# Optimization experiments

Hardware: AMD Instinct MI355X
Metric: run time of the kernel (lower is better)

Reference implementation:

```python
import math
import jax
import jax.numpy as jnp
from jax import lax


D_MODEL = 1024
BATCH = 2
SEQ = 16384
DEPTH = 4

GRID_W = 64
CTX_LEN = 256
N_MIXERS = 3
D_FF = 4 * D_MODEL
NORM_EPS = 1e-6

DN_K_HEADS = 8
DN_V_HEADS = 16
DN_HEAD_K = 128
DN_HEAD_V = 128
DN_GROUP = DN_V_HEADS // DN_K_HEADS
DN_K_DIM = DN_K_HEADS * DN_HEAD_K
DN_V_DIM = DN_V_HEADS * DN_HEAD_V
DN_QKV_DIM = 2 * DN_K_DIM + DN_V_DIM
DN_IN_DIM = DN_QKV_DIM + DN_V_DIM + 4 * DN_V_HEADS
SHORT_CONV = 5
DN_CHUNK = 64

GLA_HEADS = 4
GLA_K_DIM = D_MODEL // 2
GLA_V_DIM = D_MODEL
GLA_HEAD_K = GLA_K_DIM // GLA_HEADS
GLA_HEAD_V = GLA_V_DIM // GLA_HEADS
GLA_GATE_RANK = 16
GLA_GATE_NORMALIZER = 16.0
GLA_IN_DIM = 2 * GLA_K_DIM + 2 * GLA_V_DIM + 2 * GLA_GATE_RANK
GLA_CHUNK = 64

ATTN_Q_HEADS = 8
ATTN_KV_HEADS = 2
ATTN_HEAD_DIM = 128
ATTN_GROUP = ATTN_Q_HEADS // ATTN_KV_HEADS
ATTN_Q_DIM = ATTN_Q_HEADS * ATTN_HEAD_DIM
ATTN_KV_DIM = ATTN_KV_HEADS * ATTN_HEAD_DIM
ATTN_IN_DIM = ATTN_Q_DIM + 2 * ATTN_KV_DIM
Q_BLOCK = 128
ROPE_THETA = 10000.0


F32 = jnp.float32


def rms_norm(x, g):
    xf = x.astype(F32)
    y = xf * lax.rsqrt(jnp.mean(xf * xf, axis=-1, keepdims=True) + NORM_EPS)
    return (y * g.astype(F32)).astype(x.dtype)


def l2_normalize(x):
    xf = x.astype(F32)
    return xf * lax.rsqrt(jnp.sum(xf * xf, axis=-1, keepdims=True) + NORM_EPS)


def modulate(h, shift, scale):
    return h * (1.0 + scale) + shift


def squared_relu_ffn(h, w1, w2):
    return jnp.square(jax.nn.relu(h @ w1)) @ w2


def short_conv(u, w):
    n = u.shape[1]
    pad = SHORT_CONV // 2
    up = jnp.pad(u, ((0, 0), (pad, pad), (0, 0)))
    out = up[:, 0:n] * w[:, 0]
    for tap in range(1, SHORT_CONV):
        out = out + up[:, tap:tap + n] * w[:, tap]
    return out


def to_chunks(t, chunk):
    b, h, n = t.shape[:3]
    t = t.reshape((b, h, n // chunk, chunk) + t.shape[3:])
    return jnp.moveaxis(t, 2, 0)


def from_chunks(t):
    t = jnp.moveaxis(t, 0, 2)
    b, h, nc, chunk = t.shape[:4]
    return t.reshape((b, h, nc * chunk) + t.shape[4:])


def time_flip(t):
    return jnp.flip(t, axis=2)


def identity(t):
    return t


def axial_rope_tables(n_rows):
    row = jnp.repeat(jnp.arange(n_rows), GRID_W).astype(F32)
    col = jnp.tile(jnp.arange(GRID_W), n_rows).astype(F32)
    axis_dim = ATTN_HEAD_DIM // 2
    inv_freq = jnp.power(ROPE_THETA, -jnp.arange(0, axis_dim, 2, dtype=F32) / axis_dim)
    ang_row = row[:, None] * inv_freq
    ang_col = col[:, None] * inv_freq
    return jnp.cos(ang_row), jnp.sin(ang_row), jnp.cos(ang_col), jnp.sin(ang_col)


def rotate_pairs(x, cos, sin):
    x1, x2 = jnp.split(x, 2, axis=-1)
    cs, sn = cos[:, None, :], sin[:, None, :]
    return jnp.concatenate([x1 * cs - x2 * sn, x1 * sn + x2 * cs], axis=-1)


def apply_axial_rope(x, tables):
    cos_r, sin_r, cos_c, sin_c = tables
    xf = x.astype(F32)
    half = ATTN_HEAD_DIM // 2
    y = jnp.concatenate([rotate_pairs(xf[..., :half], cos_r, sin_r),
                         rotate_pairs(xf[..., half:], cos_c, sin_c)], axis=-1)
    return y.astype(x.dtype)


def gated_delta_rule(q, k, v, g, beta, state):
    c = DN_CHUNK
    tri = jnp.tril(jnp.ones((c, c), dtype=bool))
    strict = jnp.tril(jnp.ones((c, c), dtype=bool), -1)
    eye = jnp.eye(c, dtype=F32)

    def step(s, xs):
        qc, kc, vc, gc, bc = xs
        qc = jnp.repeat(qc, DN_GROUP, axis=1)
        kc = jnp.repeat(kc, DN_GROUP, axis=1)
        gcum = jnp.cumsum(gc, axis=-1)
        decay = jnp.exp(jnp.where(tri, gcum[..., :, None] - gcum[..., None, :], -jnp.inf))
        kk = jnp.einsum('bhid,bhjd->bhij', kc, kc)
        m = jnp.where(strict, bc[..., :, None] * kk * decay, 0.0)
        rhs = jnp.concatenate([vc * bc[..., None], kc * (bc * jnp.exp(gcum))[..., None]], axis=-1)
        sol = lax.linalg.triangular_solve(eye + m, rhs, left_side=True, lower=True, unit_diagonal=True)
        u, w = sol[..., :DN_HEAD_V], sol[..., DN_HEAD_V:]
        v_new = u - jnp.einsum('bhid,bhdv->bhiv', w, s)
        a_qk = jnp.einsum('bhid,bhjd->bhij', qc, kc) * decay
        o = (jnp.einsum('bhid,bhdv->bhiv', qc * jnp.exp(gcum)[..., None], s)
             + jnp.einsum('bhij,bhjv->bhiv', a_qk, v_new))
        tail = jnp.exp(gcum[..., -1:] - gcum)
        s = (s * jnp.exp(gcum[..., -1])[..., None, None]
             + jnp.einsum('bhjd,bhjv->bhdv', kc * tail[..., None], v_new))
        return s, o

    xs = (to_chunks(q, c), to_chunks(k, c), to_chunks(v, c), to_chunks(g, c), to_chunks(beta, c))
    state, o = lax.scan(step, state, xs)
    return from_chunks(o), state


def gla_rule(q, k, v, gk, state):
    c = GLA_CHUNK
    tri = jnp.tril(jnp.ones((c, c), dtype=bool))[:, :, None]

    def step(s, xs):
        qc, kc, vc, gc = xs
        bcum = jnp.cumsum(gc, axis=-2)
        rel = jnp.exp(jnp.where(tri, bcum[..., :, None, :] - bcum[..., None, :, :], -jnp.inf))
        a_qk = jnp.einsum('bhid,bhjd,bhijd->bhij', qc, kc, rel)
        o = (jnp.einsum('bhij,bhjv->bhiv', a_qk, vc)
             + jnp.einsum('bhid,bhdv->bhiv', qc * jnp.exp(bcum), s))
        last = bcum[..., -1:, :]
        s = (s * jnp.exp(last[..., 0, :])[..., None]
             + jnp.einsum('bhjd,bhjv->bhdv', kc * jnp.exp(last - bcum), vc))
        return s, o

    xs = (to_chunks(q, c), to_chunks(k, c), to_chunks(v, c), to_chunks(gk, c))
    state, o = lax.scan(step, state, xs)
    return from_chunks(o), state


def deltanet_mixer(hx, hc, w_in, conv_w, a_log, dt_bias, norm_g, w_out, with_ctx_out):
    def project(h):
        bsz, n, _ = h.shape
        p = h @ w_in
        qkv = jax.nn.silu(short_conv(p[..., :DN_QKV_DIM], conv_w))
        z = p[..., DN_QKV_DIM:DN_QKV_DIM + DN_V_DIM]
        ab = p[..., DN_QKV_DIM + DN_V_DIM:].astype(F32)
        q = l2_normalize(qkv[..., :DN_K_DIM].reshape(bsz, n, DN_K_HEADS, DN_HEAD_K)) * DN_HEAD_K ** -0.5
        k = l2_normalize(qkv[..., DN_K_DIM:2 * DN_K_DIM].reshape(bsz, n, DN_K_HEADS, DN_HEAD_K))
        v = qkv[..., 2 * DN_K_DIM:].reshape(bsz, n, DN_V_HEADS, DN_HEAD_V).astype(F32)
        a = ab[..., :2 * DN_V_HEADS].reshape(bsz, n, 2, DN_V_HEADS)
        b = ab[..., 2 * DN_V_HEADS:].reshape(bsz, n, 2, DN_V_HEADS)
        g = -jnp.exp(a_log.astype(F32)) * jax.nn.softplus(a + dt_bias.astype(F32))
        beta = jax.nn.sigmoid(b)
        return (jnp.swapaxes(q, 1, 2), jnp.swapaxes(k, 1, 2), jnp.swapaxes(v, 1, 2),
                jnp.moveaxis(g, 1, -1), jnp.moveaxis(beta, 1, -1), z)

    qx, kx, vx, gx, bx, zx = project(hx)
    qc, kc, vc, gc, bc, zc = project(hc)
    bsz = hx.shape[0]
    out_x, out_c = [], []
    for d in range(2):
        flip = time_flip if d == 1 else identity
        state0 = jnp.zeros((bsz, DN_V_HEADS, DN_HEAD_K, DN_HEAD_V), F32)
        oc, state_c = gated_delta_rule(flip(qc), flip(kc), flip(vc), flip(gc[:, d]), flip(bc[:, d]), state0)
        ox, _ = gated_delta_rule(flip(qx), flip(kx), flip(vx), flip(gx[:, d]), flip(bx[:, d]), state_c)
        out_x.append(flip(ox))
        out_c.append(flip(oc))

    def readout(o, z):
        bsz_, n = z.shape[:2]
        o = rms_norm(jnp.swapaxes(o, 1, 2), norm_g)
        o = o * jax.nn.silu(z.reshape(bsz_, n, DN_V_HEADS, DN_HEAD_V).astype(F32))
        return o.reshape(bsz_, n, DN_V_DIM).astype(z.dtype) @ w_out

    yx = readout(out_x[0] + out_x[1], zx)
    yc = readout(out_c[0] + out_c[1], zc) if with_ctx_out else None
    return yx, yc


def gla_mixer(hx, hc, w_in, gate_w2, gate_b2, norm_g, w_out, with_ctx_out):
    def project(h):
        bsz, n, _ = h.shape
        p = h @ w_in
        q = p[..., :GLA_K_DIM].reshape(bsz, n, GLA_HEADS, GLA_HEAD_K).astype(F32) * GLA_HEAD_K ** -0.5
        k = p[..., GLA_K_DIM:2 * GLA_K_DIM].reshape(bsz, n, GLA_HEADS, GLA_HEAD_K).astype(F32)
        v = p[..., 2 * GLA_K_DIM:2 * GLA_K_DIM + GLA_V_DIM].reshape(bsz, n, GLA_HEADS, GLA_HEAD_V).astype(F32)
        gate = p[..., 2 * GLA_K_DIM + GLA_V_DIM:2 * GLA_K_DIM + 2 * GLA_V_DIM]
        low = p[..., 2 * GLA_K_DIM + 2 * GLA_V_DIM:].reshape(bsz, n, 2, GLA_GATE_RANK)
        logits = jnp.einsum('btdr,drk->btdk', low, gate_w2) + gate_b2
        gk = jax.nn.log_sigmoid(logits.astype(F32)) / GLA_GATE_NORMALIZER
        gk = gk.reshape(bsz, n, 2, GLA_HEADS, GLA_HEAD_K).transpose(0, 2, 3, 1, 4)
        return jnp.swapaxes(q, 1, 2), jnp.swapaxes(k, 1, 2), jnp.swapaxes(v, 1, 2), gk, gate

    qx, kx, vx, gx, zx = project(hx)
    qc, kc, vc, gc, zc = project(hc)
    bsz = hx.shape[0]
    out_x, out_c = [], []
    for d in range(2):
        flip = time_flip if d == 1 else identity
        state0 = jnp.zeros((bsz, GLA_HEADS, GLA_HEAD_K, GLA_HEAD_V), F32)
        oc, state_c = gla_rule(flip(qc), flip(kc), flip(vc), flip(gc[:, d]), state0)
        ox, _ = gla_rule(flip(qx), flip(kx), flip(vx), flip(gx[:, d]), state_c)
        out_x.append(flip(ox))
        out_c.append(flip(oc))

    def readout(o, z):
        bsz_, n = z.shape[:2]
        o = rms_norm(jnp.swapaxes(o, 1, 2), norm_g)
        o = o * jax.nn.silu(z.reshape(bsz_, n, GLA_HEADS, GLA_HEAD_V).astype(F32))
        return o.reshape(bsz_, n, GLA_V_DIM).astype(z.dtype) @ w_out

    yx = readout(out_x[0] + out_x[1], zx)
    yc = readout(out_c[0] + out_c[1], zc) if with_ctx_out else None
    return yx, yc


def attention_mixer(hx, hc, w_in, q_norm_g, k_norm_g, w_out, rope, with_ctx_out):
    def project(h):
        bsz, n, _ = h.shape
# ... rest of the reference not shown
```

## Files before the change

### kernel.hip

```cpp
#include <hip/hip_runtime.h>
#include <hip/hip_bf16.h>
#include <hip/hip_cooperative_groups.h>
#include <cstdio>
#include <cstdint>
namespace cg = cooperative_groups;
__device__ __forceinline__ int opaque_tid() { int t = threadIdx.x; asm volatile("" : "+v"(t)); return t; }
namespace pg8 {
#define PG8_LAS __attribute__((address_space(3)))
typedef unsigned short bf16_t;
typedef short bf16x8 __attribute__((ext_vector_type(8)));
typedef float f32x4 __attribute__((ext_vector_type(4)));
typedef unsigned u32x4 __attribute__((ext_vector_type(4)));
constexpr int BM = 256, BK = 64, HALF = 128, HTB = HALF * BK * 2  , STAGE_BYTES = 8 * HTB, NXCD = 8, WGM = 8;

__host__ __device__ __forceinline__ int lds_byte(int r, int c) { const int st = (r >> 4) * 2 + (c >> 5), rr = r & 15, cc = c & 31, ob = rr * 64 + cc * 2; return st * 1024 + (ob ^ (((ob >> 9) & 1) << 5)); }
__host__ __device__ __forceinline__ void stage_rc(int b, int& R, int& C) { const int st = b / 1024, sb = b % 1024, swz = sb ^ (((sb >> 9) & 1) << 5); R = (st >> 1) * 16 + swz / 64; C = (st & 1) * 32 + (swz % 64) / 2; }
__host__ __device__ __forceinline__ int perm32(int rho) { const int n = rho >> 4, i = rho & 15; return 8 * (i >> 2) + 4 * n + (i & 3); }

struct Unit { int pm, pn, k0, nt; };
struct Gemm { const bf16_t* A; const bf16_t* Bt; int M, N, K; };

struct StaticOrder {
    int nM, nN, nwg, G, c, ntf, NS, nMc;
    __host__ __device__ void init(int M, int N, int G_, int c_, int ntf_, int NS_ = 1, int nMc_ = 0) { nM = M / BM; nN = N / BM; nwg = nM * nN; G = G_; c = c_; ntf = ntf_; NS = NS_; nMc = nMc_; }
// ... 342 lines not shown
    pv_d0(o, vb0 + (int)SHM_V, pa0, pa1, pa2, pa3); partialSM(pA0, pA1, m_reg, mnA, alA);
    __syncthreads(); SWAIT(); SWRITE(1, SO);
    RESC(alA); __syncthreads();
  }
  SBAR(); qkt(pB0, pB1, (bf16*)((char*)K_lds + SHM_K), qr, r32, hi);
  finishSM(pA0, pA1, alA, l_reg, pa0, pa1, pa2, pa3); SBAR();
  pv_d0(o, vb0, pa0, pa1, pa2, pa3); partialSM(pB0, pB1, m_reg, mnB, alB);
  __syncthreads(); RESC(alB);
  finishSM(pB0, pB1, alB, l_reg, pa0, pa1, pa2, pa3); SBAR();
  pv_d0(o, vb0 + (int)SHM_V, pa0, pa1, pa2, pa3);
  if (hi == 0) li_l[r32] = l_reg; asm volatile("s_waitcnt lgkmcnt(0)" ::: "memory");
  float rli[16];
#pragma unroll
  for (int r = 0; r < 16; ++r) rli[r] = __builtin_amdgcn_rcpf(li_l[crow(r, hi)]);
  bf16* Ow = Ob + (long)(wid * QBLK) * LDO;
#pragma unroll
  for (int r = 0; r < 16; ++r) { int orow = crow(r, hi);
    for (int d0 = 0; d0 < 4; ++d0) Ow[(long)orow * LDO + d0 * 32 + r32] = __float2bfloat16(o[d0][r] * rli[r]); }
#undef SLOAD
#undef SWRITE
#undef SWAIT
#undef RESC
}

}
#define LAS __attribute__((address_space(3)))
typedef unsigned short bf16_t;
typedef short bf16x8 __attribute__((ext_vector_type(8)));
typedef short s16x4 __attribute__((ext_vector_type(4)));
typedef float f32x4 __attribute__((ext_vector_type(4)));
typedef float f32x16 __attribute__((ext_vector_type(16)));
typedef unsigned u32x4 __attribute__((ext_vector_type(4)));
typedef unsigned u32x2 __attribute__((ext_vector_type(2)));
using pg8::cvtpk_s; using pg8::bf_lo; using pg8::bf_hi; using pg8::silu_f;

constexpr int DM = 1024, SEQ = 16384, CTXL = 256, NLAT = 2 * SEQ, MROWS = NLAT + 2 * CTXL, DFF = 4096;
constexpr float EPS = 1e-6f;
constexpr size_t MiB = 1u << 20;
constexpr size_t WS_BAR = 512 * 1024, WS_BAR_BYTES = 16384;
constexpr size_t WS_MOD = 0, WS_CTX = 1 * MiB, WS_WT = 4 * MiB, WS_H = 41 * MiB, WS_AB = 106 * MiB, WS_RSTD = 115 * MiB, WS_P = 118 * MiB, WS_O = 378 * MiB, WS_END = 508 * MiB;
constexpr size_t WT_A = WS_WT, WT_Z = WS_WT + 9 * MiB, WT_O = WS_WT + 13 * MiB, WT_1 = WS_WT + 17 * MiB, WT_2 = WS_WT + 25 * MiB;
constexpr size_t WS_QM = 313 * MiB, WS_KM = 378 * MiB, WS_OGLA = 443 * MiB, WS_AQ = 41 * MiB, WS_EL = 74 * MiB;
constexpr size_t WS_SEND = 77 * MiB, WS_DSUM = 93 * MiB;
constexpr size_t WS_TP = 4 * MiB, WS_HALO = 378 * MiB;
constexpr size_t WS_QR = 216 * MiB, WS_KR = 281 * MiB, WS_VR = 298 * MiB;
constexpr int SKV = SEQ + CTXL;
constexpr int LDS_BYTES = 155648;
enum { OP_MOD, OP_PREP, OP_GEMM_IN, OP_DNSCAN, OP_DNREDO, OP_GEMM_Z, OP_GEMM_OUT, OP_NORM2, OP_FFN1, OP_FFN2, OP_GLAPREP, OP_GLASCAN, OP_GLAGATE, OP_QKROPE, OP_ATTN, OP_DNHALO, OP_DNCONV, OP_DNT, OP_GLASTATE };

struct Args { const float* in[25]; float* out; unsigned char* ws; int ph_lo, ph_hi; };

__device__ __forceinline__ float wave_sum(float v) {
#pragma unroll
    for (int o = 1; o < 64; o <<= 1) v += __shfl_xor(v, o);
    return v;
}
__device__ __forceinline__ float softplus_f(float x) { return x > 20.f ? x : log1pf(__expf(x)); }
__device__ __forceinline__ float logsigmoid_f(float x) { return fminf(x, 0.f) - log1pf(__expf(-fabsf(x))); }
__device__ __forceinline__ bf16_t f2bf(float f) { return (bf16_t)(cvtpk_s(f, 0.f) & 0xffffu); }
__device__ __forceinline__ float bf2f(bf16_t v) { return __builtin_bit_cast(float, (unsigned)v << 16); }

__device__ __forceinline__ void transpose_item(const float* W, int ldw, int c0, int ncols, int K, bf16_t* WT, int row_off, LAS float* scr, int item, int lane) {
    const int nblk = ncols / 32, kb = item / nblk, nb = item % nblk, k0 = 64 * kb, n0 = 32 * nb;
    {
        const int kr = lane >> 3, n4 = 4 * (lane & 7); f32x4 v[8];
#pragma unroll
        for (int i = 0; i < 8; ++i) v[i] = *(const f32x4*)(W + (size_t)(k0 + kr + 8 * i) * ldw + c0 + n0 + n4);
#pragma unroll
        for (int i = 0; i < 8; ++i) { LAS float* d = scr + (kr + 8 * i) * 33 + n4; d[0] = v[i][0]; d[1] = v[i][1]; d[2] = v[i][2]; d[3] = v[i][3]; }
    }
    asm volatile("s_waitcnt lgkmcnt(0)" ::: "memory");
    const int c = lane & 7;
#pragma unroll
    for (int j = 0; j < 4; ++j) { const int n = (lane >> 3) + 8 * j; const LAS float* s = scr + (8 * c) * 33 + n;
        u32x4 o; o.x = cvtpk_s(s[0 * 33], s[1 * 33]); o.y = cvtpk_s(s[2 * 33], s[3 * 33]); o.z = cvtpk_s(s[4 * 33], s[5 * 33]); o.w = cvtpk_s(s[6 * 33], s[7 * 33]);
        *(u32x4*)(WT + (size_t)(row_off + n0 + n) * K + k0 + 8 * c) = o; }
    asm volatile("s_waitcnt lgkmcnt(0)" ::: "memory");
}
__device__ __forceinline__ void transpose_mat(const float* W, int ldw, int c0, int ncols, int K, bf16_t* WT, int row_off, LAS float* scr, int gw, int NGW, int lane) {
    const int nitems = (K / 64) * (ncols / 32);
    for (int it = gw; it < nitems; it += NGW) transpose_item(W, ldw, c0, ncols, K, WT, row_off, scr, it, lane);
}
__device__ __forceinline__ void normmod_rows(const float* xl, const float* xc, const float* g, const float* modl, int sidx, bf16_t* H, int gw, int NGW, int lane,
                                             const float* part = nullptr, const float* pgate = nullptr, float* ctx_dst = nullptr) {
    for (int row0 = gw; row0 < MROWS; row0 += 2 * NGW) {
        const int row1 = row0 + NGW; const bool has1 = row1 < MROWS; const int rows[2] = {row0, has1 ? row1 : row0};
        f32x4 v[2][4]; float ss[2] = {0.f, 0.f};
#pragma unroll
        for (int q = 0; q < 2; ++q) { const int row = rows[q]; const float* xr = row < NLAT ? xl + (size_t)row * DM : xc + (size_t)(row - NLAT) * DM;
#pragma unroll
            for (int j = 0; j < 4; ++j) v[q][j] = *(const f32x4*)(xr + 4 * lane + 256 * j);
            if (part && row >= NLAT) {
#pragma unroll
                for (int j = 0; j < 4; ++j) { const int c = 4 * lane + 256 * j; const size_t po = (size_t)(row - NLAT) * 1024 + c;
                    const f32x4 ps = (*(const f32x4*)(part + po) + *(const f32x4*)(part + po + (size_t)512 * 1024)) + (*(const f32x4*)(part + po + (size_t)2 * 512 * 1024) + *(const f32x4*)(part + po + (size_t)3 * 512 * 1024));
                    v[q][j] = v[q][j] + *(const f32x4*)(pgate + c) * ps;
                    if (!(q == 1 && !has1)) *(f32x4*)(ctx_dst + (size_t)(row - NLAT) * 1024 + c) = v[q][j]; }
            } }
#pragma unroll
        for (int q = 0; q < 2; ++q)
#pragma unroll
            for (int j = 0; j < 4; ++j) ss[q] += (v[q][j][0] * v[q][j][0] + v[q][j][1] * v[q][j][1]) + (v[q][j][2] * v[q][j][2] + v[q][j][3] * v[q][j][3]);
#pragma unroll
        for (int q = 0; q < 2; ++q) {
            if (q == 1 && !has1) break;
            const int row = rows[q]; const int mi = row < SEQ ? 0 : (row < NLAT ? 1 : 2);
            const float* sh = modl + (size_t)mi * 6144 + (size_t)sidx * 1024; const float* sc = sh + 1024;
            const float rinv = rsqrtf(wave_sum(ss[q]) * (1.f / DM) + EPS);
#pragma unroll
            for (int j = 0; j < 4; ++j) { const int c = 4 * lane + 256 * j; const f32x4 gg = *(const f32x4*)(g + c), s1 = *(const f32x4*)(sc + c), s0 = *(const f32x4*)(sh + c);
                f32x4 y;
#pragma unroll
                for (int e = 0; e < 4; ++e) y[e] = v[q][j][e] * rinv * gg[e] * (1.f + s1[e]) + s0[e];
                u32x2 w; w.x = cvtpk_s(y[0], y[1]); w.y = cvtpk_s(y[2], y[3]); *(u32x2*)(H + (size_t)row * DM + c) = w; }
        }
    }
}
#define BAR_LDS() do { asm volatile("s_waitcnt lgkmcnt(0)" ::: "memory"); __builtin_amdgcn_s_barrier(); asm volatile("" ::: "memory"); } while (0)
__device__ __forceinline__ int crow(int x, int h) { return (x & 3) + 8 * (x >> 2) + 4 * h; }
#define MFMA32(a, b, c) __builtin_amdgcn_mfma_f32_32x32x16_bf16((a), (b), (c), 0, 0, 0)
__device__ __forceinline__ bf16x8 frag_nat(const LAS bf16_t* img, int LD, int row, int ks, int h) { return *(const LAS bf16x8*)(img + row * LD + 16 * ks + 8 * h); }
__device__ __forceinline__ bf16x8 frag_perm(const LAS bf16_t* img, int LD, int row, int ks, int h) {
    const s16x4 lo = *(const LAS s16x4*)(img + row * LD + 16 * ks + 4 * h), hi = *(const LAS s16x4*)(img + row * LD + 16 * ks + 8 + 4 * h);
    return __builtin_shufflevector(lo, hi, 0, 1, 2, 3, 4, 5, 6, 7);
}
__device__ __forceinline__ s16x4 tr4(const LAS bf16_t* p) { return __builtin_bit_cast(s16x4, __builtin_amdgcn_ds_read_tr16_b64_v4i16((LAS s16x4*)p)); }
__device__ __forceinline__ bf16x8 frag_tr(const LAS bf16_t* img, int LD, int m0, int ks, int lane) {
    const int i16 = lane & 15, q = i16 >> 2, p = i16 & 3, blk = (lane >> 4) & 1, h = lane >> 5;
    const LAS bf16_t* a = img + (16 * ks + 4 * h + q) * LD + m0 + 16 * blk + 4 * p;
    const s16x4 lo = tr4(a), hi = tr4(a + 8 * LD);
    return __builtin_shufflevector(lo, hi, 0, 1, 2, 3, 4, 5, 6, 7);
}
__device__ __forceinline__ bf16x8 pack_step(const f32x16& x, int s) {
    u32x4 p; p.x = cvtpk_s(x[8 * s + 0], x[8 * s + 1]); p.y = cvtpk_s(x[8 * s + 2], x[8 * s + 3]); p.z = cvtpk_s(x[8 * s + 4], x[8 * s + 5]); p.w = cvtpk_s(x[8 * s + 6], x[8 * s + 7]);
    return __builtin_bit_cast(bf16x8, p);
}
__device__ __forceinline__ void dn_halo_phase(const bf16_t* P, bf16_t* HALO, int G) {
    const int tid = opaque_tid();
    for (size_t e = (size_t)blockIdx.x * 512 + tid; e < (size_t)520 * 4 * 512; e += (size_t)G * 512) {
        const int c = (int)(e & 511), j = (int)((e >> 9) & 3), rb = (int)(e >> 11);
        const int row = rb * 64 + (j < 2 ? j : 60 + j);
        ((u32x4*)(HALO + ((size_t)rb * 4 + j) * 4096))[c] = ((const u32x4*)(P + (size_t)row * 4096))[c];
    }
}
__device__ __forceinline__ void unpack8(const u32x4 v, float (&f)[8]) { f[0] = bf_lo(v.x); f[1] = bf_hi(v.x); f[2] = bf_lo(v.y); f[3] = bf_hi(v.y); f[4] = bf_lo(v.z); f[5] = bf_hi(v.z); f[6] = bf_lo(v.w); f[7] = bf_hi(v.w); }
__device__ __forceinline__ void dn_conv_phase(bf16_t* P, const bf16_t* HALO, const float* conv_w, int G) {
    const int tid = opaque_tid(), col0 = 8 * tid;
    float cw[8][5];
#pragma unroll
    for (int c = 0; c < 8; ++c)
#pragma unroll
        for (int tap = 0; tap < 5; ++tap) cw[c][tap] = conv_w[(size_t)(col0 + c) * 5 + tap];
    const int kind = col0 < 1024 ? 0 : (col0 < 2048 ? 1 : 2);
    for (int rb = blockIdx.x; rb < 520; rb += G) {
        const int cs = rb < 512 ? (rb & 255) : ((rb - 512) & 3); const bool sfirst = cs == 0, slast = rb < 512 ? cs == 255 : cs == 3;
        const u32x4 zero = (u32x4){0u, 0u, 0u, 0u};
        bf16_t* base = P + (size_t)rb * 64 * 4096 + col0;
        u32x4 w0 = sfirst ? zero : *(const u32x4*)(HALO + ((size_t)(rb - 1) * 4 + 2) * 4096 + col0);
        u32x4 w1 = sfirst ? zero : *(const u32x4*)(HALO + ((size_t)(rb - 1) * 4 + 3) * 4096 + col0);
        u32x4 w2 = *(const u32x4*)(base), w3 = *(const u32x4*)(base + 4096);
#pragma unroll 4
        for (int rr = 0; rr < 64; ++rr) {
            u32x4 w4;
            if (rr + 2 < 64) w4 = *(const u32x4*)(base + (size_t)(rr + 2) * 4096);
            else w4 = slast ? zero : *(const u32x4*)(HALO + ((size_t)(rb + 1) * 4 + (rr + 2 - 64)) * 4096 + col0);
            float x0[8], x1[8], x2[8], x3[8], x4[8], y[8];
            unpack8(w0, x0); unpack8(w1, x1); unpack8(w2, x2); unpack8(w3, x3); unpack8(w4, x4);
            float ss = 0.f;
#pragma unroll
            for (int c = 0; c < 8; ++c) { const float a = x0[c] * cw[c][0] + x1[c] * cw[c][1] + x2[c] * cw[c][2] + x3[c] * cw[c][3] + x4[c] * cw[c][4]; y[c] = silu_f(a); ss += y[c] * y[c]; }
            float sc = 1.f;
            if (kind < 2) { ss += __shfl_xor(ss, 1); ss += __shfl_xor(ss, 2); ss += __shfl_xor(ss, 4); ss += __shfl_xor(ss, 8); sc = rsqrtf(ss + EPS) * (kind == 0 ? 0.08838834764831845f : 1.f); }
            u32x4 o; o.x = cvtpk_s(y[0] * sc, y[1] * sc); o.y = cvtpk_s(y[2] * sc, y[3] * sc); o.z = cvtpk_s(y[4] * sc, y[5] * sc); o.w = cvtpk_s(y[6] * sc, y[7] * sc);
            *(u32x4*)(base + (size_t)rr * 4096) = o;
            w0 = w1; w1 = w2; w2 = w3; w3 = w4;
        }
    }
}
// ... 755 lines not shown
    nloc = mine > 0u ? mine : 1u; nx = cnt > 0u ? cnt : 1u;
}

__device__ __forceinline__ void xcd_barrier(const XcdBarrier& b) {
    asm volatile("s_waitcnt vmcnt(0)" ::: "memory");
    __syncthreads();
    if (threadIdx.x == 0) {
        unsigned* bar = b.bar;
        __builtin_amdgcn_s_waitcnt(0);
        unsigned nloc = b.st[0], nx = b.st[1];
        if (nloc == 0u) { xcd_barrier_complete(bar, b.x, nloc, nx); b.st[0] = nloc; b.st[1] = nx; }
        const unsigned old = xb_add(&bar[XB_XSUB(b.x)], 1u);
        const unsigned gen = old / nloc;
        if (old + 1u == (gen + 1u) * nloc) {
            __builtin_amdgcn_fence(__ATOMIC_RELEASE, "agent");
            asm volatile("s_waitcnt vmcnt(0)" ::: "memory");
            const unsigned og = xb_add(&bar[XB_TOP], 1u);
            const unsigned tg = og / nx;
            if (og + 1u == (tg + 1u) * nx) xb_add(&bar[XB_TOPGEN], 1u);
            else XB_SPIN(xb_ld(&bar[XB_TOPGEN]) == tg, bar);
            __builtin_amdgcn_fence(__ATOMIC_ACQUIRE, "agent");
            xb_add(&bar[XB_XGEN(b.x)], 1u);
            asm volatile("s_waitcnt vmcnt(0)" ::: "memory");
        } else {
            XB_SPIN(xb_ld(&bar[XB_XGEN(b.x)]) == gen, bar);
            __builtin_amdgcn_fence(__ATOMIC_ACQUIRE, "agent");
            asm volatile("s_waitcnt vmcnt(0)" ::: "memory");
        }
    }
    __syncthreads();
}

#define DUP_DN 0
#define DN_VARIANT 0
#define DN_VAR_PARITY0 0
#define DUP_GLA 0
#define DUP_ATT 0
#define DUP_GIN 0
#define DUP_FFN1 0
constexpr unsigned long long pack_ops(const int* ops, int n) { unsigned long long v = 0; for (int i = 0; i < n; ++i) v |= (unsigned long long)ops[i] << (5 * i); return v; }
struct OpList { unsigned long long code; int n; };
constexpr OpList make_list(int mix) {
    int ops[16] = {}; int n = 0;
    ops[n++] = OP_PREP; ops[n++] = OP_GEMM_IN; if (DUP_GIN && mix != 0) ops[n++] = OP_GEMM_IN;
    if (mix == 0) { ops[n++] = OP_DNCONV; ops[n++] = OP_DNT; ops[n++] = OP_DNSCAN; if (DUP_DN) ops[n++] = OP_DNSCAN; ops[n++] = OP_DNREDO; ops[n++] = OP_GEMM_Z; }
    else if (mix == 1) { ops[n++] = OP_GLAPREP; ops[n++] = OP_GLASTATE; ops[n++] = OP_GLASCAN; ops[n++] = OP_GLAGATE; }
    else { ops[n++] = OP_QKROPE; ops[n++] = OP_ATTN; if (DUP_ATT) ops[n++] = OP_ATTN; }
    ops[n++] = OP_GEMM_OUT; ops[n++] = OP_NORM2; ops[n++] = OP_FFN1; if (DUP_FFN1 && mix != 0) ops[n++] = OP_FFN1; ops[n++] = OP_FFN2;
    return OpList{pack_ops(ops, n), n};
}
constexpr OpList L_DN = make_list(0), L_GL = make_list(1), L_AT = make_list(2);
constexpr int NPHASE = 1 + 2 * L_DN.n + L_GL.n + L_AT.n;
__device__ __forceinline__ void decode_phase(int ph, int& layer, int& op) {
    if (ph == 0) { layer = 0; op = OP_MOD; return; }
    int p = ph - 1;
    if (p < L_DN.n) { layer = 0; op = (int)((L_DN.code >> (5 * p)) & 31ull); return; } p -= L_DN.n;
    if (p < L_GL.n) { layer = 1; op = (int)((L_GL.code >> (5 * p)) & 31ull); return; } p -= L_GL.n;
    if (p < L_AT.n) { layer = 2; op = (int)((L_AT.code >> (5 * p)) & 31ull); return; } p -= L_AT.n;
    layer = 3; op = (int)((L_DN.code >> (5 * p)) & 31ull);
}

__global__ void __launch_bounds__(512, 2) mega(Args args) {
    extern __shared__ __attribute__((aligned(16))) unsigned char lds_raw[];
    LAS unsigned char* lds = (LAS unsigned char*)lds_raw;
    cg::grid_group grid = cg::this_grid();
    volatile LAS unsigned* xb_st = (volatile LAS unsigned*)(lds + LDS_BYTES - 64);
    if (threadIdx.x < 2) xb_st[threadIdx.x] = 0u;
    __syncthreads();
    const XcdBarrier xbar = xcd_barrier_post((unsigned*)(args.ws + WS_BAR), xb_st);
    const int G = gridDim.x, NGW = G * 8;
    unsigned char* ws = args.ws;
    const float* x_in = args.in[0]; const float* c_in = args.in[1]; const float* ctx_in = args.in[2]; const float* cctx_in = args.in[3];
    const float* ada_w = args.in[4]; const float* ada_b = args.in[5]; const float* norm_mix_g = args.in[6]; const float* norm_ffn_g = args.in[7];
    const float* ffn_w1 = args.in[8]; const float* ffn_w2 = args.in[9];
    float* MOD = (float*)(ws + WS_MOD); float* CTXC = (float*)(ws + WS_CTX); bf16_t* H = (bf16_t*)(ws + WS_H); float* ABF = (float*)(ws + WS_AB); float* RSTD = (float*)(ws + WS_RSTD);
    bf16_t* PB = (bf16_t*)(ws + WS_P); float* out = args.out;

    for (int ph = args.ph_lo; ph < args.ph_hi; ++ph) {
        int layer, op; decode_phase(ph, layer, op);
        const int mix = layer % 3, slot = layer / 3;
        const float* modl = MOD + (size_t)layer * 3 * 6144;
        const float* xl = layer == 0 ? x_in : out; const float* xc = layer == 0 ? ctx_in : CTXC;
        if (op == OP_MOD) {
            const int tid = opaque_tid(), lane = tid & 63, wave = __builtin_amdgcn_readfirstlane(tid >> 6); const int gw = blockIdx.x * 8 + wave; (void)lane; (void)gw; (void)tid;
            LAS float* sl = (LAS float*)lds; LAS float* red = sl + 3 * 1024;
            for (int e = tid; e < 3 * 1024; e += 512) { const float v = e < 2048 ? c_in[e] : cctx_in[e - 2048]; sl[e] = silu_f(v); }
            __syncthreads();
            for (int item = blockIdx.x; item < 4 * 96; item += G) {
                const int ly = item / 96, col = (item % 96) * 64 + lane;
                const float* wp = ada_w + ((size_t)ly * 1024 + 128 * wave) * 6144 + col;
                float a0 = 0.f, a1 = 0.f, a2 = 0.f;
#pragma unroll 8
                for (int k = 0; k < 128; ++k) { const float wv = wp[(size_t)k * 6144]; const int kk = 128 * wave + k; a0 += sl[kk] * wv; a1 += sl[1024 + kk] * wv; a2 += sl[2048 + kk] * wv; }
                red[(wave * 3 + 0) * 64 + lane] = a0; red[(wave * 3 + 1) * 64 + lane] = a1; red[(wave * 3 + 2) * 64 + lane] = a2;
                __syncthreads();
                if (tid < 192) { const int m = tid >> 6; float s = ada_b[(size_t)ly * 6144 + col];
#pragma unroll
                    for (int w2 = 0; w2 < 8; ++w2) s += red[(w2 * 3 + m) * 64 + lane];
                    MOD[((size_t)ly * 3 + m) * 6144 + col] = s; }
                __syncthreads();
            }
        } else if (op == OP_PREP) {
            const int tid = opaque_tid(), lane = tid & 63, wave = __builtin_amdgcn_readfirstlane(tid >> 6); const int gw = blockIdx.x * 8 + wave; (void)lane; (void)gw; (void)tid;
            LAS float* scr = (LAS float*)(lds + wave * 16384);
            unsigned z0 = 0u; asm volatile("" : "+v"(z0)); const u32x4 zv = (u32x4){z0, z0, z0, z0};
            bf16_t* wtA = (bf16_t*)(ws + WT_A); bf16_t* wtZ = (bf16_t*)(ws + WT_Z); bf16_t* wtO = (bf16_t*)(ws + WT_O); bf16_t* wt1 = (bf16_t*)(ws + WT_1); bf16_t* wt2 = (bf16_t*)(ws + WT_2);
            if (mix == 0) {
                const float* w_in = args.in[10] + (size_t)slot * 1024 * 6208; const float* w_out = args.in[15] + (size_t)slot * 2048 * 1024;
                transpose_mat(w_in, 6208, 0, 4096, 1024, wtA, 0, scr, gw, NGW, lane);
                transpose_mat(w_in, 6208, 6144, 64, 1024, wtA, 4096, scr, gw, NGW, lane);
                for (size_t e = (size_t)blockIdx.x * 512 + tid; e < (size_t)192 * 1024 * 2 / 16; e += (size_t)G * 512) ((u32x4*)(wtA + (size_t)4160 * 1024))[e] = zv;
            } else if (mix == 1) {
                const float* w_in = args.in[16]; const float* w_out = args.in[20];
                transpose_mat(w_in, 3104, 0, 3104, 1024, wtA, 0, scr, gw, NGW, lane);
                for (size_t e = (size_t)blockIdx.x * 512 + tid; e < (size_t)224 * 1024 * 2 / 16; e += (size_t)G * 512) ((u32x4*)(wtA + (size_t)3104 * 1024))[e] = zv;
                transpose_mat(w_out, 1024, 0, 1024, 1024, wtO, 0, scr, gw, NGW, lane);
            } else {
                const float* w_in = args.in[21]; const float* w_out = args.in[24];
                transpose_mat(w_in, 1536, 0, 1536, 1024, wtA, 0, scr, gw, NGW, lane);
                transpose_mat(w_out, 1024, 0, 1024, 1024, wtO, 0, scr, gw, NGW, lane);
            }
            if (mix != 0) {
                transpose_mat(ffn_w1 + (size_t)layer * 1024 * 4096, 4096, 0, 4096, 1024, wt1, 0, scr, gw, NGW, lane);
                transpose_mat(ffn_w2 + (size_t)layer * 4096 * 1024, 1024, 0, 1024, 4096, wt2, 0, scr, gw, NGW, lane);
            }
            if (layer >= 1) normmod_rows(xl, xc, norm_mix_g + (size_t)layer * 1024, modl, 0, H, gw, NGW, lane, ABF, MOD + ((size_t)(layer - 1) * 3 + 2) * 6144 + 5 * 1024, CTXC);
            else normmod_rows(xl, xc, norm_mix_g + (size_t)layer * 1024, modl, 0, H, gw, NGW, lane);
        } else if (op == OP_DNREDO) {
            const int tid = opaque_tid(), lane = tid & 63, wave = __builtin_amdgcn_readfirstlane(tid >> 6); const int gw = blockIdx.x * 8 + wave; (void)lane; (void)gw; (void)tid;
            LAS float* scr = (LAS float*)(lds + wave * 16384);
            const float* w_in = args.in[10] + (size_t)slot * 1024 * 6208; const float* w_out = args.in[15] + (size_t)slot * 2048 * 1024;
            transpose_mat(w_in, 6208, 4096, 2048, 1024, (bf16_t*)(ws + WT_Z), 0, scr, gw, NGW, lane);
            transpose_mat(w_out, 1024, 0, 1024, 2048, (bf16_t*)(ws + WT_O), 0, scr, gw, NGW, lane);
            transpose_mat(ffn_w1 + (size_t)layer * 1024 * 4096, 4096, 0, 4096, 1024, (bf16_t*)(ws + WT_1), 0, scr, gw, NGW, lane);
            transpose_mat(ffn_w2 + (size_t)layer * 4096 * 1024, 1024, 0, 1024, 4096, (bf16_t*)(ws + WT_2), 0, scr, gw, NGW, lane);
            normmod_rows(xl, xc, norm_mix_g + (size_t)layer * 1024, modl, 0, H, gw, NGW, lane);
            const bf16_t* OB = (const bf16_t*)(ws + WS_O);
            for (int row = gw; row < MROWS; row += NGW) {
                const u32x4* p = (const u32x4*)(OB + (size_t)row * 2048 + 32 * lane); float ss = 0.f;
#pragma unroll
                for (int v = 0; v < 4; ++v) { const u32x4 q = p[v]; const float a0 = bf_lo(q.x), a1 = bf_hi(q.x), a2 = bf_lo(q.y), a3 = bf_hi(q.y), a4 = bf_lo(q.z), a5 = bf_hi(q.z), a6 = bf_lo(q.w), a7 = bf_hi(q.w);
                    ss += (a0 * a0 + a1 * a1) + (a2 * a2 + a3 * a3) + (a4 * a4 + a5 * a5) + (a6 * a6 + a7 * a7); }
                ss += __shfl_xor(ss, 1); ss += __shfl_xor(ss, 2);
                if ((lane & 3) == 0) RSTD[(size_t)row * 16 + (lane >> 2)] = rsqrtf(ss * (1.f / 128.f) + EPS);
            }
        } else if (op == OP_DNHALO) {
            dn_halo_phase(PB, (bf16_t*)(ws + WS_HALO), G);
        } else if (op == OP_DNCONV) {
            dn_conv_phase(PB, (const bf16_t*)(ws + WS_HALO), args.in[11] + (size_t)slot * 4096 * 5, G);
        } else if (op == OP_DNT) {
            dn_t_phase(lds, PB, ABF, (bf16_t*)(ws + WS_TP), args.in[12] + (size_t)slot * 32, args.in[13] + (size_t)slot * 32, G);
            {
                unsigned z0 = 0u; asm volatile("" : "+v"(z0)); const u32x4 zv = (u32x4){z0, z0, z0, z0}; u32x4* zp = (u32x4*)(ws + WS_O);
                for (size_t e = (size_t)blockIdx.x * 512 + opaque_tid(); e < (size_t)MROWS * 2048 * 2 / 16; e += (size_t)G * 512) zp[e] = zv;
            }
        } else if (op == OP_NORM2) {
            const int tid = opaque_tid(), lane = tid & 63, wave = __builtin_amdgcn_readfirstlane(tid >> 6); const int gw = blockIdx.x * 8 + wave; (void)lane; (void)gw; (void)tid;
            if (layer < 3) normmod_rows(out, xc, norm_ffn_g + (size_t)layer * 1024, modl, 3, H, gw, NGW, lane, ABF, modl + (size_t)2 * 6144 + 2 * 1024, CTXC);
            else normmod_rows(out, CTXC, norm_ffn_g + (size_t)layer * 1024, modl, 3, H, gw, NGW, lane);
        } else if (op == OP_GEMM_IN || op == OP_GEMM_Z || op == OP_GEMM_OUT || op == OP_FFN1 || op == OP_FFN2) {
            pg8::Gemm g; pg8::Epi E;
            E.mode = 0; E.O = PB; E.ldc = 4096; E.tail_pn = -1; E.halo = nullptr; E.F = ABF; E.ldf = 64; E.nf = 64; E.rstd = RSTD; E.ng = args.in[14] + (size_t)slot * 128;
            E.src_lat = xl; E.src_ctx = xc; E.dst_lat = out; E.dst_ctx = CTXC; E.mod = modl; E.gidx = 2;
            g.M = (layer == 3 && op != OP_GEMM_IN) ? NLAT : MROWS; g.A = H; g.K = 1024;
            bf16_t* OBUF = (bf16_t*)(ws + (mix == 1 ? WS_OGLA : WS_O));
            if (op == OP_GEMM_IN) {
                g.Bt = (const bf16_t*)(ws + WT_A);
                if (mix == 0) { g.N = 4352; E.ldc = 4096; E.tail_pn = 16; E.ldf = 64; E.nf = 64; E.halo = (bf16_t*)(ws + WS_HALO); }
                else if (mix == 1) { g.N = 3328; E.ldc = 3072; E.tail_pn = 12; E.ldf = 32; E.nf = 32; }
                else { g.N = 1536; E.ldc = 1536; }
            } else if (op == OP_GEMM_Z) {
                g.Bt = (const bf16_t*)(ws + WT_Z); g.N = 2048; E.mode = 2; E.O = OBUF; E.ldc = 2048;
            } else if (op == OP_GEMM_OUT) {
                g.A = OBUF; g.K = mix == 0 ? 2048 : 1024; g.Bt = (const bf16_t*)(ws + WT_O); g.N = 1024; E.mode = 3; E.gidx = 2;
            } else if (op == OP_FFN1) {
                g.Bt = (const bf16_t*)(ws + WT_1); g.N = 4096; E.mode = 1; E.ldc = 4096;
            } else {
                g.A = PB; g.K = 4096; g.Bt = (const bf16_t*)(ws + WT_2); g.N = 1024; E.mode = 3; E.gidx = 5; E.src_lat = out; E.src_ctx = CTXC;
            }
            const bool splitc = (E.mode == 3 && layer < 3);
            E.part = ABF; E.ntf = g.K / 64;
            pg8::StaticOrder S; if (splitc) S.init(NLAT, g.N, G, (int)blockIdx.x, g.K / 64, 4, 2); else S.init(g.M, g.N, G, (int)blockIdx.x, g.K / 64);
#ifndef NO_GEMM
            pg8::gemm_phase<pg8::Epi, pg8::StaticOrder, true, true>(lds, g, S, E);
#endif
        } else if (op == OP_DNSCAN) {
#ifndef NO_DN
            if (DN_VARIANT && (ph & 1) == 0) dn_scan3<DN_VARIANT>(lds, PB, ABF, (const bf16_t*)(ws + WS_TP), (bf16_t*)(ws + WS_O)); else dn_scan3<0>(lds, PB, ABF, (const bf16_t*)(ws + WS_TP), (bf16_t*)(ws + WS_O));
#endif
        } else if (op == OP_GLAPREP) {
            gla_prep_phase(lds, PB, ABF, args.in[17], args.in[18], (bf16_t*)(ws + WS_QM), (bf16_t*)(ws + WS_KM), (bf16_t*)(ws + WS_AQ), (float*)(ws + WS_EL), G);
        } else if (op == OP_GLASTATE) {
            gla_scan3<0>(lds, PB, (const bf16_t*)(ws + WS_QM), (const bf16_t*)(ws + WS_KM), (const bf16_t*)(ws + WS_AQ), (const float*)(ws + WS_EL), (bf16_t*)(ws + WS_OGLA), (float*)(ws + WS_SEND), (float*)(ws + WS_DSUM));
        } else if (op == OP_GLASCAN) {
#ifndef NO_GLA
            gla_scan3<1>(lds, PB, (const bf16_t*)(ws + WS_QM), (const bf16_t*)(ws + WS_KM), (const bf16_t*)(ws + WS_AQ), (const float*)(ws + WS_EL), (bf16_t*)(ws + WS_OGLA), (float*)(ws + WS_SEND), (float*)(ws + WS_DSUM));
#endif
        } else if (op == OP_GLAGATE) {
            const int tid = opaque_tid(), lane = tid & 63, wave = __builtin_amdgcn_readfirstlane(tid >> 6); const int gw = blockIdx.x * 8 + wave; (void)lane; (void)gw; (void)tid;
            bf16_t* OB = (bf16_t*)(ws + WS_OGLA); const float* ng = args.in[19];
            for (int row = gw; row < MROWS; row += NGW) {
                u32x4* p = (u32x4*)(OB + (size_t)row * 1024 + 16 * lane); const u32x4* gp = (const u32x4*)(PB + (size_t)row * 3072 + 2048 + 16 * lane); const u32x4* pb2 = (const u32x4*)(PB + (size_t)row * 3072 + 16 * lane);
                float o[16], z[16]; float ss = 0.f;
#pragma unroll
                for (int v = 0; v < 2; ++v) { const u32x4 q = p[v], gq = gp[v], q2 = pb2[v];
                    o[8 * v + 0] = bf_lo(q.x) + bf_lo(q2.x); o[8 * v + 1] = bf_hi(q.x) + bf_hi(q2.x); o[8 * v + 2] = bf_lo(q.y) + bf_lo(q2.y); o[8 * v + 3] = bf_hi(q.y) + bf_hi(q2.y); o[8 * v + 4] = bf_lo(q.z) + bf_lo(q2.z); o[8 * v + 5] = bf_hi(q.z) + bf_hi(q2.z); o[8 * v + 6] = bf_lo(q.w) + bf_lo(q2.w); o[8 * v + 7] = bf_hi(q.w) + bf_hi(q2.w);
                    z[8 * v + 0] = bf_lo(gq.x); z[8 * v + 1] = bf_hi(gq.x); z[8 * v + 2] = bf_lo(gq.y); z[8 * v + 3] = bf_hi(gq.y); z[8 * v + 4] = bf_lo(gq.z); z[8 * v + 5] = bf_hi(gq.z); z[8 * v + 6] = bf_lo(gq.w); z[8 * v + 7] = bf_hi(gq.w); }
#pragma unroll
                for (int e = 0; e < 16; ++e) ss += o[e] * o[e];
                ss += __shfl_xor(ss, 1); ss += __shfl_xor(ss, 2); ss += __shfl_xor(ss, 4); ss += __shfl_xor(ss, 8);
                const float rs = rsqrtf(ss * (1.f / 256.f) + EPS); const int cb = (16 * lane) & 255;
#pragma unroll
                for (int v = 0; v < 2; ++v) { float rr[8];
#pragma unroll
                    for (int e = 0; e < 8; ++e) rr[e] = o[8 * v + e] * rs * ng[cb + 8 * v + e] * silu_f(z[8 * v + e]);
                    u32x4 wv; wv.x = cvtpk_s(rr[0], rr[1]); wv.y = cvtpk_s(rr[2], rr[3]); wv.z = cvtpk_s(rr[4], rr[5]); wv.w = cvtpk_s(rr[6], rr[7]); p[v] = wv; }
            }
        } else if (op == OP_QKROPE) {
            const int tid = opaque_tid(), lane = tid & 63, wave = __builtin_amdgcn_readfirstlane(tid >> 6); const int gw = blockIdx.x * 8 + wave; (void)lane; (void)gw; (void)tid;
            bf16_t* QR = (bf16_t*)(ws + WS_QR); bf16_t* KR = (bf16_t*)(ws + WS_KR); bf16_t* VR = (bf16_t*)(ws + WS_VR);
            const float* qg = args.in[22]; const float* kg = args.in[23];
            const int hf = lane >> 5, j = lane & 31, e1 = 64 * hf + j, e2 = e1 + 32;
            const float inv_freq = exp2f(-(float)(2 * j) * (1.f / 64.f) * 13.287712379549449f);
            const float gq1 = qg[e1], gq2 = qg[e2], gk1 = kg[e1], gk2 = kg[e2];
            for (int rowa = gw; rowa < MROWS; rowa += 2 * NGW) {
                float x1[2][10], x2[2][10]; unsigned short va[2][4]; int rws[2]; rws[0] = rowa; rws[1] = rowa + NGW < MROWS ? rowa + NGW : rowa;
#pragma unroll
                for (int q = 0; q < 2; ++q) { const bf16_t* pr = PB + (size_t)rws[q] * 1536;
#pragma unroll
                    for (int hd = 0; hd < 10; ++hd) { x1[q][hd] = bf2f(pr[hd * 128 + e1]); x2[q][hd] = bf2f(pr[hd * 128 + e2]); }
                    va[q][0] = pr[1280 + e1]; va[q][1] = pr[1280 + e2]; va[q][2] = pr[1408 + e1]; va[q][3] = pr[1408 + e2]; }
#pragma unroll
                for (int q = 0; q < 2; ++q) {
                    if (q == 1 && rowa + NGW >= MROWS) break;
                    const int row = rws[q];
                    const bool lat = row < NLAT; const int b = lat ? row / SEQ : (row - NLAT) / CTXL; const int tpos = lat ? row % SEQ : (row - NLAT) % CTXL;
                    float cs = 1.f, sn = 0.f;
                    if (lat) { const float pos = (float)(hf == 0 ? tpos / 64 : tpos % 64); const float ang = pos * inv_freq; sn = sinf(ang); cs = cosf(ang); }
                    const int kpos = lat ? tpos : SEQ + tpos;
#pragma unroll
                    for (int hd = 0; hd < 10; ++hd) {
                        const float a1 = x1[q][hd], a2 = x2[q][hd];
                        const float rinv = rsqrtf(wave_sum(a1 * a1 + a2 * a2) * (1.f / 128.f) + EPS);
                        const float y1 = a1 * rinv * (hd < 8 ? gq1 : gk1), y2 = a2 * rinv * (hd < 8 ? gq2 : gk2);
                        const float o1 = y1 * cs - y2 * sn, o2 = y1 * sn + y2 * cs;
                        bf16_t* dst = hd < 8 ? QR + (size_t)row * 1024 + hd * 128 : KR + ((size_t)(b * 2 + (hd - 8)) * SKV + kpos) * 128;
                        dst[e1] = f2bf(o1); dst[e2] = f2bf(o2);
                    }
#pragma unroll
                    for (int kv = 0; kv < 2; ++kv) { bf16_t* dst = VR + ((size_t)(b * 2 + kv) * SKV + kpos) * 128; dst[e1] = va[q][2 * kv]; dst[e2] = va[q][2 * kv + 1]; }
                }
            }
        } else if (op == OP_ATTN) {
            const attn::bf16* QR = (const attn::bf16*)(ws + WS_QR); const attn::bf16* KR = (const attn::bf16*)(ws + WS_KR); const attn::bf16* VR = (const attn::bf16*)(ws + WS_VR);
            attn::bf16* OB = (attn::bf16*)(ws + WS_O);
            for (int u = blockIdx.x; u < 1024 + 16; u += G) {
                size_t qoff, koff; int seq;
                if (u < 1024) { const int pair = u >> 8, b = pair >> 1, kvh = pair & 1, hh = (u >> 6) & 3, qb = u & 63, head = kvh * 4 + hh;
                    qoff = ((size_t)b * SEQ + (size_t)qb * 256) * 1024 + head * 128; koff = (size_t)(b * 2 + kvh) * SKV * 128; seq = SKV; }
                else { const int jx = u - 1024, b = jx >> 3, head = jx & 7, kvh = head >> 2;
                    qoff = ((size_t)NLAT + (size_t)b * CTXL) * 1024 + head * 128; koff = ((size_t)(b * 2 + kvh) * SKV + SEQ) * 128; seq = CTXL; }
                __syncthreads();
#ifndef NO_ATT
                attn::attn_dense_body<attn::bf16>(QR + qoff, KR + koff, VR + koff, OB + qoff, seq, (char*)lds_raw);
#endif
            }
        }
        if (ph + 1 < args.ph_hi) { if (ph == 0) grid.sync(); else xcd_barrier(xbar); }
    }
}

#ifndef MK_MULTI
#define MK_MULTI 0
#endif
extern "C" void kernel_launch(void* const* d_in, const int* in_sizes, int n_in, void* d_out, int out_size, void* d_ws, size_t ws_size, hipStream_t stream) {
    static int grid = 0;
    if (grid == 0) {
        if (n_in != 25 || ws_size < WS_END) { fprintf(stderr, "kernel_launch: unexpected n_in %d / ws_size %zu (need %zu)\n", n_in, ws_size, (size_t)WS_END); grid = -1; return; }
        int dev = 0, cus = 0, per_cu = 0;
        hipGetDevice(&dev); hipDeviceGetAttribute(&cus, hipDeviceAttributeMultiprocessorCount, dev);
        if (hipFuncSetAttribute((const void*)mega, hipFuncAttributeMaxDynamicSharedMemorySize, LDS_BYTES) != hipSuccess) { fprintf(stderr, "kernel_launch: hipFuncSetAttribute failed\n"); grid = -1; return; }
        if (hipOccupancyMaxActiveBlocksPerMultiprocessor(&per_cu, (const void*)mega, 512, LDS_BYTES) != hipSuccess || per_cu < 1) { fprintf(stderr, "kernel_launch: occupancy query says %d\n", per_cu); per_cu = 1; }
        (void)hipGetLastError();
        grid = cus * 1;
    }
    if (grid < 0) return;
    if (hipMemsetAsync((char*)d_ws + WS_BAR, 0, WS_BAR_BYTES, stream) != hipSuccess) { fprintf(stderr, "kernel_launch: memset of barrier words failed\n"); return; }
    Args a{};
    for (int i = 0; i < 25; ++i) a.in[i] = (const float*)d_in[i];
    a.out = (float*)d_out; a.ws = (unsigned char*)d_ws;
#if MK_MULTI
    for (int ph = 0; ph < NPHASE; ++ph) { a.ph_lo = ph; a.ph_hi = ph + 1; hipLaunchKernelGGL(mega, dim3(grid), dim3(512), LDS_BYTES, stream, a); }
#else
    a.ph_lo = 0; a.ph_hi = NPHASE;
    void* kargs[] = {&a};
    hipError_t e = hipLaunchCooperativeKernel((const void*)mega, dim3(grid), dim3(512), kargs, LDS_BYTES, stream);
    if (e != hipSuccess) fprintf(stderr, "cooperative launch failed: %s (grid %d)\n", hipGetErrorString(e), grid);
#endif
}
```

Before: 11.18 ms.

## Split context FFN2 K across eight slices and vectorise adaLN modulation GEMV

The split-K partial-sum path for the context rows of FFN2 now uses eight K slices instead of four, with partials written to the WS_O workspace. The following norm/modulate phase sums a variable number of partials, so more workgroups can share the small context GEMM. The adaLN modulation GEMV now has each lane handle four columns through f32x4 loads, giving fewer, wider work items and wider LDS reductions. The barrier condition also changes so the grid-wide sync after phase 0 becomes an XCD barrier unless ph_lo is negative, which risks breaking the ordering that phase 0 relied on.

```diff
diff --git a/kernel.hip b/kernel.hip
--- a/kernel.hip
+++ b/kernel.hip
@@ -448,7 +448,7 @@
     for (int it = gw; it < nitems; it += NGW) transpose_item(W, ldw, c0, ncols, K, WT, row_off, scr, it, lane);
 }
 __device__ __forceinline__ void normmod_rows(const float* xl, const float* xc, const float* g, const float* modl, int sidx, bf16_t* H, int gw, int NGW, int lane,
-                                             const float* part = nullptr, const float* pgate = nullptr, float* ctx_dst = nullptr) {
+                                             const float* part = nullptr, const float* pgate = nullptr, float* ctx_dst = nullptr, int pns = 4) {
     for (int row0 = gw; row0 < MROWS; row0 += 2 * NGW) {
         const int row1 = row0 + NGW; const bool has1 = row1 < MROWS; const int rows[2] = {row0, has1 ? row1 : row0};
         f32x4 v[2][4]; float ss[2] = {0.f, 0.f};
@@ -459,7 +459,9 @@
             if (part && row >= NLAT) {
 #pragma unroll
                 for (int j = 0; j < 4; ++j) { const int c = 4 * lane + 256 * j; const size_t po = (size_t)(row - NLAT) * 1024 + c;
-                    const f32x4 ps = (*(const f32x4*)(part + po) + *(const f32x4*)(part + po + (size_t)512 * 1024)) + (*(const f32x4*)(part + po + (size_t)2 * 512 * 1024) + *(const f32x4*)(part + po + (size_t)3 * 512 * 1024));
+                    f32x4 ps = *(const f32x4*)(part + po);
+#pragma unroll
+                    for (int sl_ = 1; sl_ < 8; ++sl_) if (sl_ < pns) ps += *(const f32x4*)(part + po + (size_t)sl_ * 512 * 1024);
                     v[q][j] = v[q][j] + *(const f32x4*)(pgate + c) * ps;
                     if (!(q == 1 && !has1)) *(f32x4*)(ctx_dst + (size_t)(row - NLAT) * 1024 + c) = v[q][j]; }
             } }
@@ -1381,22 +1383,22 @@
         const float* modl = MOD + (size_t)layer * 3 * 6144;
         const float* xl = layer == 0 ? x_in : out; const float* xc = layer == 0 ? ctx_in : CTXC;
         if (op == OP_MOD) {
-            const int tid = opaque_tid(), lane = tid & 63, wave = __builtin_amdgcn_readfirstlane(tid >> 6); const int gw = blockIdx.x * 8 + wave; (void)lane; (void)gw; (void)tid;
+            const int tid = opaque_tid(), lane = tid & 63, wave = __builtin_amdgcn_readfirstlane(tid >> 6);
             LAS float* sl = (LAS float*)lds; LAS float* red = sl + 3 * 1024;
             for (int e = tid; e < 3 * 1024; e += 512) { const float v = e < 2048 ? c_in[e] : cctx_in[e - 2048]; sl[e] = silu_f(v); }
             __syncthreads();
-            for (int item = blockIdx.x; item < 4 * 96; item += G) {
-                const int ly = item / 96, col = (item % 96) * 64 + lane;
-                const float* wp = ada_w + ((size_t)ly * 1024 + 128 * wave) * 6144 + col;
-                float a0 = 0.f, a1 = 0.f, a2 = 0.f;
+            for (int item = blockIdx.x; item < 4 * 24; item += G) {
+                const int ly = item / 24, cb = (item % 24) * 256;
+                const float* wp = ada_w + ((size_t)ly * 1024 + 128 * wave) * 6144 + cb + 4 * lane;
+                f32x4 a0 = {0.f, 0.f, 0.f, 0.f}, a1 = a0, a2 = a0;
 #pragma unroll 8
-                for (int k = 0; k < 128; ++k) { const float wv = wp[(size_t)k * 6144]; const int kk = 128 * wave + k; a0 += sl[kk] * wv; a1 += sl[1024 + kk] * wv; a2 += sl[2048 + kk] * wv; }
-                red[(wave * 3 + 0) * 64 + lane] = a0; red[(wave * 3 + 1) * 64 + lane] = a1; red[(wave * 3 + 2) * 64 + lane] = a2;
+                for (int k = 0; k < 128; ++k) { const f32x4 wv = *(const f32x4*)(wp + (size_t)k * 6144); const int kk = 128 * wave + k; a0 += sl[kk] * wv; a1 += sl[1024 + kk] * wv; a2 += sl[2048 + kk] * wv; }
+                *(LAS f32x4*)(red + (wave * 3 + 0) * 256 + 4 * lane) = a0; *(LAS f32x4*)(red + (wave * 3 + 1) * 256 + 4 * lane) = a1; *(LAS f32x4*)(red + (wave * 3 + 2) * 256 + 4 * lane) = a2;
                 __syncthreads();
-                if (tid < 192) { const int m = tid >> 6; float s = ada_b[(size_t)ly * 6144 + col];
-#pragma unroll
-                    for (int w2 = 0; w2 < 8; ++w2) s += red[(w2 * 3 + m) * 64 + lane];
-                    MOD[((size_t)ly * 3 + m) * 6144 + col] = s; }
+                for (int idx = tid; idx < 768; idx += 512) { const int m = idx >> 8, cc = idx & 255; float sacc = ada_b[(size_t)ly * 6144 + cb + cc];
+#pragma unroll
+                    for (int w2 = 0; w2 < 8; ++w2) sacc += red[(w2 * 3 + m) * 256 + cc];
+                    MOD[((size_t)ly * 3 + m) * 6144 + cb + cc] = sacc; }
                 __syncthreads();
             }
         } else if (op == OP_PREP) {
@@ -1423,7 +1425,7 @@
                 transpose_mat(ffn_w1 + (size_t)layer * 1024 * 4096, 4096, 0, 4096, 1024, wt1, 0, scr, gw, NGW, lane);
                 transpose_mat(ffn_w2 + (size_t)layer * 4096 * 1024, 1024, 0, 1024, 4096, wt2, 0, scr, gw, NGW, lane);
             }
-            if (layer >= 1) normmod_rows(xl, xc, norm_mix_g + (size_t)layer * 1024, modl, 0, H, gw, NGW, lane, ABF, MOD + ((size_t)(layer - 1) * 3 + 2) * 6144 + 5 * 1024, CTXC);
+            if (layer >= 1) normmod_rows(xl, xc, norm_mix_g + (size_t)layer * 1024, modl, 0, H, gw, NGW, lane, (const float*)(ws + WS_O), MOD + ((size_t)(layer - 1) * 3 + 2) * 6144 + 5 * 1024, CTXC, 8);
             else normmod_rows(xl, xc, norm_mix_g + (size_t)layer * 1024, modl, 0, H, gw, NGW, lane);
         } else if (op == OP_DNREDO) {
             const int tid = opaque_tid(), lane = tid & 63, wave = __builtin_amdgcn_readfirstlane(tid >> 6); const int gw = blockIdx.x * 8 + wave; (void)lane; (void)gw; (void)tid;
@@ -1478,8 +1480,9 @@
                 g.A = PB; g.K = 4096; g.Bt = (const bf16_t*)(ws + WT_2); g.N = 1024; E.mode = 3; E.gidx = 5; E.src_lat = out; E.src_ctx = CTXC;
             }
             const bool splitc = (E.mode == 3 && layer < 3);
-            E.part = ABF; E.ntf = g.K / 64;
-            pg8::StaticOrder S; if (splitc) S.init(NLAT, g.N, G, (int)blockIdx.x, g.K / 64, 4, 2); else S.init(g.M, g.N, G, (int)blockIdx.x, g.K / 64);
+            const int nsl = (op == OP_FFN2) ? 8 : 4;
+            E.part = (op == OP_FFN2) ? (float*)(ws + WS_O) : ABF; E.ntf = g.K / 64;
+            pg8::StaticOrder S; if (splitc) S.init(NLAT, g.N, G, (int)blockIdx.x, g.K / 64, nsl, 2); else S.init(g.M, g.N, G, (int)blockIdx.x, g.K / 64);
 #ifndef NO_GEMM
             pg8::gemm_phase<pg8::Epi, pg8::StaticOrder, true, true>(lds, g, S, E);
 #endif
@@ -1565,7 +1568,7 @@
 #endif
             }
         }
-        if (ph + 1 < args.ph_hi) { if (ph == 0) grid.sync(); else xcd_barrier(xbar); }
+        if (ph + 1 < args.ph_hi) { if (args.ph_lo < 0) grid.sync(); else xcd_barrier(xbar); }
     }
 }
 
```

Result: no change. 11.12 ms (-0.5%).
